# Performance work log

Measured on AMD Instinct MI355X. Metric: run time of the kernel, lower is better.

The kernel has to match this reference:

```python
"""Four layers of a bidirectional hybrid encoder trunk with adaLN conditioning.

Even layers: one sub-layer whose single combined input projection feeds two parallel
head groups, (A) a LongNet-style mixture of dilated sliding-window attentions with
rotary positions and (B) a short gated depthwise width-3 convolution. Each branch has
a SiLU gate path. The branch outputs are concatenated and go through one output
projection.
Odd layers: one sub-layer running (C), a chunked gMLP spatial-gating unit with a
128x128 position-mixing matrix per channel group and a SiLU gate path.
Every sub-layer: RMSNorm pre-norm, adaLN shift/scale from c, adaLN-gated residual add.
Then one final RMSNorm.

Inputs:  x (BATCH, SEQ, D_MODEL) float32, c (BATCH, D_MODEL) float32, plus per-layer
         parameters stacked over even layers (ab_*) and odd layers (sg_*).
Output:  (BATCH, SEQ, D_MODEL)
"""
import jax, jax.numpy as jnp
from jax import lax
import numpy as np

D_MODEL = 2048
BATCH = 4
SEQ = 4096
DEPTH = 4

HEAD_DIM = 128
A_WIDTH = D_MODEL // 2
A_HEADS = A_WIDTH // HEAD_DIM
DILATED_PATTERNS = ((128, 1), (512, 4), (2048, 16))
ATTN_BLOCK = 64
ROPE_THETA = 10000.0
NEG_INF = -1e30
B_WIDTH = D_MODEL // 2
B_CONV = 3
C_WIDTH = D_MODEL
C_GROUPS = 8
C_CHUNK = 128
AB_IN_WIDTH = 4 * A_WIDTH + 4 * B_WIDTH
SG_IN_WIDTH = 3 * C_WIDTH
N_EVEN = (DEPTH + 1) // 2
N_ODD = DEPTH // 2
EPS = 1e-6


def rms_norm(x, g):
    xf = x.astype(jnp.float32)
    y = xf * lax.rsqrt(jnp.mean(xf * xf, axis=-1, keepdims=True) + EPS)
    return (y * g.astype(jnp.float32)).astype(x.dtype)


def layer_norm(x, g, b):
    xf = x.astype(jnp.float32)
    mu = jnp.mean(xf, axis=-1, keepdims=True)
    xc = xf - mu
    y = xc * lax.rsqrt(jnp.mean(xc * xc, axis=-1, keepdims=True) + EPS)
    return (y * g.astype(jnp.float32) + b.astype(jnp.float32)).astype(x.dtype)


def ada_modulation(c, w_mod, b_mod):
    m = jax.nn.silu(c) @ w_mod + b_mod
    shift, scale, gate = jnp.split(m, 3, axis=-1)
    return shift[:, None, :], scale[:, None, :], gate[:, None, :]


def rope(t, pos):
    half = t.shape[-1] // 2
    inv = ROPE_THETA ** (-jnp.arange(half, dtype=jnp.float32) / half)
    ang = pos[:, None] * inv[None, :]
    cos = jnp.cos(ang)[None, :, None, :]
    sin = jnp.sin(ang)[None, :, None, :]
    tf = t.astype(jnp.float32)
    t1, t2 = tf[..., :half], tf[..., half:]
    out = jnp.concatenate([t1 * cos - t2 * sin, t2 * cos + t1 * sin], axis=-1)
    return out.astype(t.dtype)


def dilated_window_attention(q, k, v, dilation, radius):
    b, h, s, hd = q.shape
    sub_len = s // dilation
    n_blk = -(-sub_len // ATTN_BLOCK)
    lp = n_blk * ATTN_BLOCK
    pad = lp - sub_len

    def to_sub(t):
        return t.reshape(b, h, sub_len, dilation, hd).transpose(0, 1, 3, 2, 4)

    qs = jnp.pad(to_sub(q), ((0, 0), (0, 0), (0, 0), (0, pad), (0, 0)))
    qb = qs.reshape(b, h, dilation, n_blk, ATTN_BLOCK, hd)
    halo = ((0, 0), (0, 0), (0, 0), (ATTN_BLOCK, pad + ATTN_BLOCK), (0, 0))
    kp = jnp.pad(to_sub(k), halo)
    vp = jnp.pad(to_sub(v), halo)

    def band(t):
        return jnp.concatenate(
            [t[:, :, :, o:o + lp].reshape(b, h, dilation, n_blk, ATTN_BLOCK, hd)
             for o in (0, ATTN_BLOCK, 2 * ATTN_BLOCK)], axis=-2)

    kb, vb = band(kp), band(vp)
    blk = jnp.arange(n_blk)[:, None, None] * ATTN_BLOCK
    q_idx = blk + jnp.arange(ATTN_BLOCK)[None, :, None]
    k_idx = blk - ATTN_BLOCK + jnp.arange(3 * ATTN_BLOCK)[None, None, :]
    valid = (jnp.abs(q_idx - k_idx) <= radius) & (k_idx >= 0) & (k_idx < sub_len)

    scores = jnp.einsum('bhrnqd,bhrnkd->bhrnqk', qb, kb,
                        preferred_element_type=jnp.float32) * (hd ** -0.5)
    scores = jnp.where(valid, scores, NEG_INF)
    m = jnp.max(scores, axis=-1, keepdims=True)
    p = jnp.exp(scores - m)
    den = jnp.sum(p, axis=-1, keepdims=True)
    o = jnp.einsum('bhrnqk,bhrnkd->bhrnqd', p, vb.astype(jnp.float32)) / den
    lse = (m + jnp.log(den))[..., 0]
    o = o.reshape(b, h, dilation, lp, hd)[:, :, :, :sub_len]
    o = o.transpose(0, 1, 3, 2, 4).reshape(b, h, s, hd)
    lse = lse.reshape(b, h, dilation, lp)[..., :sub_len].transpose(0, 1, 3, 2).reshape(b, h, s)
    return o, lse


def dilated_mixture_attention(q, k, v):
    outs, lses = [], []
    for window, dilation in DILATED_PATTERNS:
        o, lse = dilated_window_attention(q, k, v, dilation, window // (2 * dilation))
        outs.append(o)
        lses.append(lse)
    w = jax.nn.softmax(jnp.stack(lses, axis=0), axis=0)
    return jnp.einsum('pbhs,pbhsd->bhsd', w, jnp.stack(outs, axis=0))


def short_conv(u, w):
    return lax.conv_general_dilated(
        u, w[:, None, :].astype(u.dtype), window_strides=(1,), padding=((1, 1),),
        dimension_numbers=('NWC', 'WIO', 'NWC'), feature_group_count=u.shape[-1])


def mixer_ab(h, w_in, conv_w, w_out):
    b, s, _ = h.shape
    proj = h @ w_in
    cuts = np.cumsum([A_WIDTH] * 4 + [B_WIDTH] * 3).tolist()
    q, k, v, z_a, u_b, g_b, g_c, z_b = jnp.split(proj, cuts, axis=-1)
    pos = jnp.arange(s, dtype=jnp.float32)
    q = rope(q.reshape(b, s, A_HEADS, HEAD_DIM), pos).transpose(0, 2, 1, 3)
    k = rope(k.reshape(b, s, A_HEADS, HEAD_DIM), pos).transpose(0, 2, 1, 3)
    v = v.reshape(b, s, A_HEADS, HEAD_DIM).transpose(0, 2, 1, 3)
    attn = dilated_mixture_attention(q, k, v)
    y_a = attn.transpose(0, 2, 1, 3).reshape(b, s, A_WIDTH).astype(h.dtype) * jax.nn.silu(z_a)
    y_b = g_b * short_conv(g_c * u_b, conv_w) * jax.nn.silu(z_b)
    return jnp.concatenate([y_a, y_b], axis=-1) @ w_out


def mixer_sgu(h, w_in, ln_g, ln_b, w_s, b_s, w_out):
    b, s, _ = h.shape
    u, v, z = jnp.split(h @ w_in, 3, axis=-1)
    u = jax.nn.gelu(u)
    v = layer_norm(jax.nn.gelu(v), ln_g, ln_b)
    v = v.reshape(b, s // C_CHUNK, C_CHUNK, C_GROUPS, C_WIDTH // C_GROUPS)
    mixed = jnp.einsum('gts,bnsgc->bntgc', w_s, v) + b_s.T[None, None, :, :, None]
    y = u * mixed.reshape(b, s, C_WIDTH) * jax.nn.silu(z)
    return y @ w_out


def setup_inputs(seed: int = 0) -> dict:
    key = jax.random.key(seed)
    ks = jax.random.split(key, 20)
    D = D_MODEL

    def nrm(k, shape, scale):
        return jax.random.normal(k, shape, jnp.float32) * scale

    return {
        'x': nrm(ks[0], (BATCH, SEQ, D), 1.0),
        'c': nrm(ks[1], (BATCH, D), 1.0),
        'ab_norm_g': 1.0 + nrm(ks[2], (N_EVEN, D), 0.02),
        'ab_w_mod': nrm(ks[3], (N_EVEN, D, 3 * D), 0.5 * D ** -0.5),
        'ab_b_mod': nrm(ks[4], (N_EVEN, 3 * D), 0.01),
        'ab_w_in': nrm(ks[5], (N_EVEN, D, AB_IN_WIDTH), D ** -0.5),
        'ab_conv_w': nrm(ks[6], (N_EVEN, B_CONV, B_WIDTH), B_CONV ** -0.5),
        'ab_w_out': nrm(ks[7], (N_EVEN, A_WIDTH + B_WIDTH, D), (A_WIDTH + B_WIDTH) ** -0.5),
        'sg_norm_g': 1.0 + nrm(ks[8], (N_ODD, D), 0.02),
        'sg_w_mod': nrm(ks[9], (N_ODD, D, 3 * D), 0.5 * D ** -0.5),
        'sg_b_mod': nrm(ks[10], (N_ODD, 3 * D), 0.01),
        'sg_w_in': nrm(ks[11], (N_ODD, D, SG_IN_WIDTH), D ** -0.5),
        'sg_ln_g': 1.0 + nrm(ks[12], (N_ODD, C_WIDTH), 0.02),
        'sg_ln_b': nrm(ks[13], (N_ODD, C_WIDTH), 0.01),
        'sg_w_s': nrm(ks[14], (N_ODD, C_GROUPS, C_CHUNK, C_CHUNK), C_CHUNK ** -0.5),
        'sg_b_s': 1.0 + nrm(ks[15], (N_ODD, C_GROUPS, C_CHUNK), 0.01),
        'sg_w_out': nrm(ks[16], (N_ODD, C_WIDTH, D), C_WIDTH ** -0.5),
        'final_norm_g': 1.0 + nrm(ks[17], (D,), 0.02),
    }


def reference(x, c, ab_norm_g, ab_w_mod, ab_b_mod, ab_w_in, ab_conv_w, ab_w_out,
              sg_norm_g, sg_w_mod, sg_b_mod, sg_w_in, sg_ln_g, sg_ln_b, sg_w_s, sg_b_s,
              sg_w_out, final_norm_g):
    for layer in range(DEPTH):
        i = layer // 2
        if layer % 2 == 0:
            shift, scale, gate = ada_modulation(c, ab_w_mod[i], ab_b_mod[i])
            h = rms_norm(x, ab_norm_g[i]) * (1.0 + scale) + shift
            out = mixer_ab(h, ab_w_in[i], ab_conv_w[i], ab_w_out[i])
        else:
            shift, scale, gate = ada_modulation(c, sg_w_mod[i], sg_b_mod[i])
            h = rms_norm(x, sg_norm_g[i]) * (1.0 + scale) + shift
            out = mixer_sgu(h, sg_w_in[i], sg_ln_g[i], sg_ln_b[i], sg_w_s[i], sg_b_s[i], sg_w_out[i])
        x = x + gate * out
    return rms_norm(x, final_norm_g)
```

## Files before the change

### kernel.hip

```cpp
#include <hip/hip_runtime.h>
#include <hip/hip_cooperative_groups.h>
#include <cstdio>
#include <cstdint>
namespace cg = cooperative_groups;
namespace pg8 {
#define PG8_LAS __attribute__((address_space(3)))
typedef unsigned short bf16_t;
typedef short bf16x8 __attribute__((ext_vector_type(8)));
typedef float f32x4 __attribute__((ext_vector_type(4)));
typedef unsigned u32x4 __attribute__((ext_vector_type(4)));
constexpr int BM = 256, BK = 64, HALF = 128, HTB = HALF * BK * 2  , STAGE_BYTES = 8 * HTB, NXCD = 8, WGM = 8;

__host__ __device__ __forceinline__ int lds_byte(int r, int c) { const int st = (r >> 4) * 2 + (c >> 5), rr = r & 15, cc = c & 31, ob = rr * 64 + cc * 2; return st * 1024 + (ob ^ (((ob >> 9) & 1) << 5)); }
__host__ __device__ __forceinline__ void stage_rc(int b, int& R, int& C) { const int st = b / 1024, sb = b % 1024, swz = sb ^ (((sb >> 9) & 1) << 5); R = (st >> 1) * 16 + swz / 64; C = (st & 1) * 32 + (swz % 64) / 2; }
__host__ __device__ __forceinline__ int perm32(int rho) { const int n = rho >> 4, i = rho & 15; return 8 * (i >> 2) + 4 * n + (i & 3); }

struct Unit { int pm, pn; };
struct Gemm { const bf16_t* A; const bf16_t* Bt; int M, N, K, pm_mask; };

struct StaticOrder {
    int nM, nN, nwg, G, c;
    __host__ __device__ void init(int M, int N, int G_, int c_) { nM = M / BM; nN = N / BM; nwg = nM * nN; G = G_; c = c_; }
    __host__ __device__ bool next(int i, Unit& u) const {
        const long L = (long)i * G + c; if (L >= nwg) return false;
// ... 108 lines not shown
#pragma unroll
                    for (int n = 0; n < 2; ++n) acc[a][b][m][n] = (f32x4){0.f, 0.f, 0.f, 0.f};
        cur = nxt; cA = nA; cB = nB; ++ui;
        if constexpr (ALIGN_EPI) { if (wr == 1) PG8_BAR; }
    }
    PG8_WAIT_V(0);
    if constexpr (!ALIGN_EPI) { if (wr == 0) PG8_BAR; }
    PG8_BAR;
    if constexpr (Epi::AFTER_DRAIN) { E.fused(acc, cur, wr, wc, fr, fq, lds, wid, lane); S.done(cur); }
#undef PG8_SA
#undef PG8_SB
#undef PG8_STAGE
#undef PG8_LDA
#undef PG8_LDB
#undef PG8_MMA
#undef PG8_WAIT_V
#undef PG8_WAIT_L
#undef PG8_BAR
#undef PG8_SCHED
}
}

#define LAS __attribute__((address_space(3)))
typedef unsigned short bf16_t;
typedef short bf16x8 __attribute__((ext_vector_type(8)));
typedef float f32x4 __attribute__((ext_vector_type(4)));
typedef float f32x16 __attribute__((ext_vector_type(16)));
typedef unsigned u32x4 __attribute__((ext_vector_type(4)));
typedef unsigned u32x2 __attribute__((ext_vector_type(2)));
typedef unsigned short u16x4 __attribute__((ext_vector_type(4)));

constexpr int DM = 2048, NB = 4, SEQ = 4096, MTOK = NB * SEQ;
constexpr int AW = 1024;
constexpr int N_AB = 8192, N_SG = 6144;
constexpr int NWAVES = 8, NTHR = 512;
constexpr int LDS_BYTES = 135168;
constexpr int LDS_XB = LDS_BYTES - 16;
constexpr float QSCALE = 0.08838834764831845f * 1.4426950408889634f;
constexpr float LN2F = 0.6931471805599453f;

constexpr size_t SZ_WAB_IN = (size_t)N_AB * DM * 2, SZ_WOUT = (size_t)DM * DM * 2, SZ_WSG_IN = (size_t)N_SG * DM * 2;
constexpr size_t WS_WAB_IN = 0;
constexpr size_t WS_WAB_OUT = WS_WAB_IN + 2 * SZ_WAB_IN;
constexpr size_t WS_WSG_IN = WS_WAB_OUT + 2 * SZ_WOUT;
constexpr size_t WS_WSG_OUT = WS_WSG_IN + 2 * SZ_WSG_IN;
constexpr size_t WS_WS = WS_WSG_OUT + 2 * SZ_WOUT;
constexpr size_t WS_MOD = WS_WS + (size_t)2 * 8 * 128 * 128 * 2;
constexpr size_t SZ_MOD = (size_t)4 * 4 * 6144 * 4;
constexpr size_t WS_BAR = WS_MOD + SZ_MOD;
constexpr size_t SZ_BAR = 16384;
constexpr size_t WS_ROPE = WS_BAR + SZ_BAR;
constexpr size_t WS_STATS = WS_ROPE + (size_t)2 * 4096 * 64 * 4;
constexpr size_t WS_H = WS_STATS + (size_t)MTOK * 32 * 8;
constexpr size_t SZ_ACT = (size_t)MTOK * DM * 2;
constexpr size_t WS_P = WS_H + SZ_ACT;
constexpr size_t SZ_A = (size_t)MTOK * AW * 2;
constexpr size_t WS_Q = WS_P, WS_K = WS_P + SZ_A, WS_V = WS_P + 2 * SZ_A, WS_SZA = WS_P + 3 * SZ_A, WS_PP = WS_P + 4 * SZ_A, WS_GZ = WS_P + 5 * SZ_A;
constexpr size_t WS_OP = WS_P + 6 * SZ_A;
constexpr size_t WS_LSE = WS_OP + 3 * SZ_A;
constexpr size_t WS_END = WS_LSE + (size_t)3 * MTOK * 8 * 4;
constexpr size_t WS_DL = WS_P;
constexpr size_t WS_UZ = WS_P, WS_GV = WS_P + SZ_ACT;

struct Params {
    const float* in[18];
    float* out;
    unsigned char* ws;
    int ph_lo, ph_hi;
};
__device__ __forceinline__ const float* inp(const Params& P, int i) { asm volatile("" : "+s"(i)); return P.in[i]; }
enum { I_X = 0, I_C, I_AB_NG, I_AB_WMOD, I_AB_BMOD, I_AB_WIN, I_AB_CONV, I_AB_WOUT, I_SG_NG, I_SG_WMOD, I_SG_BMOD, I_SG_WIN, I_SG_LNG, I_SG_LNB, I_SG_WS, I_SG_BS, I_SG_WOUT, I_FNG };

__device__ const double kInvFreq[64] = {
1.0, 0.8659643233600653, 0.7498942093324559, 0.6493816315762113, 0.5623413251903491, 0.4869675251658631, 0.4216965034285822, 0.3651741272548377, 0.31622776601683794, 0.27384196342643613, 0.23713737056616552, 0.2053525026457146, 0.1778279410038923, 0.1539926526059492, 0.1333521432163324, 0.11547819846894582, 0.1, 0.08659643233600653, 0.07498942093324558, 0.06493816315762113, 0.05623413251903491, 0.04869675251658631, 0.042169650342858224, 0.03651741272548377, 0.03162277660168379, 0.027384196342643614, 0.023713737056616554, 0.02053525026457146, 0.01778279410038923, 0.01539926526059492, 0.01333521432163324, 0.011547819846894581, 0.01, 0.008659643233600654, 0.007498942093324558, 0.006493816315762113, 0.005623413251903491, 0.004869675251658631, 0.004216965034285823, 0.003651741272548377, 0.0031622776601683794, 0.0027384196342643613, 0.0023713737056616554, 0.002053525026457146, 0.0017782794100389228, 0.001539926526059492, 0.001333521432163324, 0.0011547819846894581, 0.001, 0.0008659643233600654, 0.0007498942093324559, 0.0006493816315762113, 0.0005623413251903491, 0.0004869675251658631, 0.00042169650342858224, 0.0003651741272548377, 0.00031622776601683794, 0.0002738419634264361, 0.00023713737056616554, 0.0002053525026457146, 0.00017782794100389227, 0.0001539926526059492, 0.0001333521432163324, 0.00011547819846894582};

__device__ __forceinline__ unsigned pk2(float lo, float hi) { unsigned r; asm("v_cvt_pk_bf16_f32 %0, %1, %2" : "=v"(r) : "v"(lo), "v"(hi)); return r; }
__device__ __forceinline__ float bf_lo(unsigned u) { return __uint_as_float(u << 16); }
__device__ __forceinline__ float bf_hi(unsigned u) { return __uint_as_float(u & 0xffff0000u); }
__device__ __forceinline__ float fexp2(float x) { return __builtin_amdgcn_exp2f(x); }
__device__ __forceinline__ float frcp(float x) { return __builtin_amdgcn_rcpf(x); }
__device__ __forceinline__ float silu_f(float x) { return x * frcp(1.f + fexp2(-1.4426950408889634f * x)); }
__device__ __forceinline__ float gelu_f(float x) { const float u = 0.7978845608028654f * (x + 0.044715f * x * x * x); return x * frcp(1.f + fexp2(-2.885390081777927f * u)); }
__device__ __forceinline__ float gelu_silu_f(float u, float z) { const float t = 0.7978845608028654f * (u + 0.044715f * u * u * u); return u * z * frcp((1.f + fexp2(-2.885390081777927f * t)) * (1.f + fexp2(-1.4426950408889634f * z))); }
__device__ __forceinline__ size_t hm(size_t row, int g) { return ((row >> 12) * 8 + g) * SEQ + (row & (SEQ - 1)); }
__device__ __forceinline__ float wave_sum(float v) {
#pragma unroll
    for (int o = 1; o < 64; o <<= 1) v += __shfl_xor(v, o);
    return v;
}
__device__ __forceinline__ void lds_wait() { asm volatile("s_waitcnt lgkmcnt(0)" ::: "memory"); }
__device__ __forceinline__ unsigned off_b(unsigned row, unsigned ch) { return 256u * row + 16u * (ch ^ (((row & 3) << 2) | ((row >> 2) & 3))); }
__device__ __forceinline__ u16x4 tr_read(unsigned lds_addr) { u16x4 r; asm volatile("ds_read_b64_tr_b16 %0, %1\n\ts_waitcnt lgkmcnt(0)" : "=&v"(r) : "v"(lds_addr) : "memory"); return r; }
__device__ __forceinline__ bf16x8 cat4(u16x4 a, u16x4 b) { bf16x8 r; r[0] = a[0]; r[1] = a[1]; r[2] = a[2]; r[3] = a[3]; r[4] = b[0]; r[5] = b[1]; r[6] = b[2]; r[7] = b[3]; return r; }

using pg8::Unit;
__device__ __forceinline__ void st8(bf16_t* p, const float (&v)[8]) { u32x4 w; w.x = pk2(v[0], v[1]); w.y = pk2(v[2], v[3]); w.z = pk2(v[4], v[5]); w.w = pk2(v[6], v[7]); *(u32x4*)p = w; }

struct EpiAB1 {
    static constexpr bool PERM = true, AFTER_DRAIN = false;
    bf16_t *q, *k, *v, *sza, *pp, *gz; const float *cosT, *sinT;
    __device__ __forceinline__ void operator()(const f32x4 (&acc)[2][2][4][2], const Unit& u, int wr, int wc, int fr, int fq) const {
        const int row0 = u.pm * 256 + wr * 64 + fr, pn = u.pn;
        if (pn < 8) {
            bf16_t* dst = pn < 4 ? q : k; const float sc = pn < 4 ? QSCALE : 1.f;
            const int head = (pn & 3) * 2 + (wc >> 1), i0 = 32 * (wc & 1) + 8 * fq;
#pragma unroll
            for (int ai = 0; ai < 2; ++ai)
#pragma unroll
                for (int m = 0; m < 4; ++m) {
                    const int row = row0 + ai * 128 + m * 16, pos = row & (SEQ - 1);
                    const f32x4* cp = (const f32x4*)(cosT + pos * 64 + i0); const f32x4* sp = (const f32x4*)(sinT + pos * 64 + i0);
                    const f32x4 c0 = cp[0], c1 = cp[1], s0 = sp[0], s1 = sp[1];
                    float o1[8], o2[8];
#pragma unroll
                    for (int j = 0; j < 4; ++j) {
                        const float a0 = acc[ai][0][m][0][j], b0 = acc[ai][1][m][0][j], a1 = acc[ai][0][m][1][j], b1 = acc[ai][1][m][1][j];
                        o1[j] = (a0 * c0[j] - b0 * s0[j]) * sc; o2[j] = (b0 * c0[j] + a0 * s0[j]) * sc;
                        o1[4 + j] = (a1 * c1[j] - b1 * s1[j]) * sc; o2[4 + j] = (b1 * c1[j] + a1 * s1[j]) * sc;
                    }
                    bf16_t* rp = dst + hm(row, head) * 128 + i0;
                    st8(rp, o1); st8(rp + 64, o2);
                }
        } else if (pn < 16) {
            const bool isv = pn < 12; bf16_t* dst = isv ? v : sza; const int dim = wc * 32 + 8 * fq;
#pragma unroll
            for (int ai = 0; ai < 2; ++ai)
#pragma unroll
                for (int m = 0; m < 4; ++m) {
                    const size_t row = row0 + ai * 128 + m * 16;
#pragma unroll
                    for (int bj = 0; bj < 2; ++bj) { float o[8];
#pragma unroll
                        for (int j = 0; j < 4; ++j) { const float a = acc[ai][bj][m][0][j], b = acc[ai][bj][m][1][j]; o[j] = isv ? a : silu_f(a); o[4 + j] = isv ? b : silu_f(b); }
                        st8(dst + hm(row, (pn & 3) * 2 + bj) * 128 + dim, o); }
                }
        } else {
            const bool isp = wc < 2; bf16_t* dst = isp ? pp : gz; const int grp = (pn - 16) >> 1, dim = ((pn - 16) & 1) * 64 + (wc & 1) * 32 + 8 * fq;
#pragma unroll
            for (int ai = 0; ai < 2; ++ai)
#pragma unroll
                for (int m = 0; m < 4; ++m) { float o[8];
#pragma unroll
                    for (int j = 0; j < 4; ++j) { const float a0 = acc[ai][0][m][0][j], b0 = acc[ai][1][m][0][j], a1 = acc[ai][0][m][1][j], b1 = acc[ai][1][m][1][j];
                        o[j] = isp ? a0 * b0 : a0 * silu_f(b0); o[4 + j] = isp ? a1 * b1 : a1 * silu_f(b1); }
                    st8(dst + hm(row0 + ai * 128 + m * 16, grp) * 128 + dim, o); }
        }
    }
};
struct EpiSG1 {
    static constexpr bool PERM = true, AFTER_DRAIN = false;
    bf16_t *uz, *gv; float* stats;
    __device__ __forceinline__ void operator()(const f32x4 (&acc)[2][2][4][2], const Unit& u, int wr, int wc, int fr, int fq) const {
        const int row0 = u.pm * 256 + wr * 64 + fr, pn = u.pn;
        if (pn < 16) {
            const int colt = pn * 128 + wc * 32 + 8 * fq;
#pragma unroll
            for (int ai = 0; ai < 2; ++ai)
#pragma unroll
                for (int m = 0; m < 4; ++m) { float o[8];
#pragma unroll
                    for (int j = 0; j < 4; ++j) { o[j] = gelu_silu_f(acc[ai][0][m][0][j], acc[ai][1][m][0][j]); o[4 + j] = gelu_silu_f(acc[ai][0][m][1][j], acc[ai][1][m][1][j]); }
                    st8(uz + (size_t)(row0 + ai * 128 + m * 16) * DM + colt, o); }
        } else {
            const int colt = (pn - 16) * 256 + wc * 32 + 8 * fq;
#pragma unroll
            for (int ai = 0; ai < 2; ++ai)
#pragma unroll
                for (int m = 0; m < 4; ++m) { const int row = row0 + ai * 128 + m * 16; float s1 = 0.f, s2 = 0.f;
#pragma unroll
                    for (int bj = 0; bj < 2; ++bj) { float o[8];
#pragma unroll
                        for (int j = 0; j < 4; ++j) { o[j] = gelu_f(acc[ai][bj][m][0][j]); o[4 + j] = gelu_f(acc[ai][bj][m][1][j]); }
#pragma unroll
                        for (int j = 0; j < 8; ++j) { s1 += o[j]; s2 += o[j] * o[j]; }
                        st8(gv + (size_t)row * DM + colt + bj * 128, o); }
                    s1 += __shfl_xor(s1, 16); s2 += __shfl_xor(s2, 16); s1 += __shfl_xor(s1, 32); s2 += __shfl_xor(s2, 32);
                    if (fq == 0) { float2 w; w.x = s1; w.y = s2; *(float2*)(stats + ((size_t)row * 32 + (pn - 16) * 4 + wc) * 2) = w; }
                }
        }
    }
};
struct EpiDelta {
    static constexpr bool PERM = true, AFTER_DRAIN = false;
    bf16_t* dl; const float* gate;
    __device__ __forceinline__ void operator()(const f32x4 (&acc)[2][2][4][2], const Unit& u, int wr, int wc, int fr, int fq) const {
        if (!dl) return;
        const int row0 = u.pm * 256 + wr * 64 + fr, col0 = u.pn * 256 + wc * 32 + 8 * fq;
        const float* gp = gate + (size_t)(u.pm >> 4) * 6144 + col0;
        f32x4 g[2][2];
#pragma unroll
        for (int bj = 0; bj < 2; ++bj)
#pragma unroll
            for (int n = 0; n < 2; ++n) g[bj][n] = *(const f32x4*)(gp + bj * 128 + n * 4);
#pragma unroll
        for (int ai = 0; ai < 2; ++ai)
#pragma unroll
            for (int m = 0; m < 4; ++m) { bf16_t* rp = dl + (size_t)(row0 + ai * 128 + m * 16) * DM + col0;
#pragma unroll
                for (int bj = 0; bj < 2; ++bj) { float o[8];
#pragma unroll
                    for (int j = 0; j < 4; ++j) { o[j] = g[bj][0][j] * acc[ai][bj][m][0][j]; o[4 + j] = g[bj][1][j] * acc[ai][bj][m][1][j]; }
                    st8(rp + bj * 128, o); } }
    }
};

__device__ __forceinline__ int src_col_ab_in(int n) { const int tile = n >> 8, rho = n & 255;
    if (tile < 8) { const int bj = rho >> 7, w = rho & 127; return tile * 256 + (w >> 6) * 128 + bj * 64 + (w & 63); }
    if (tile < 16) return n;
    return 4096 + (rho >> 6) * 1024 + 64 * (tile - 16) + (rho & 63); }
__device__ __forceinline__ int src_col_sg_in(int n) { const int tile = n >> 8, rho = n & 255;
    if (tile < 16) return rho < 128 ? 128 * tile + rho : 4096 + 128 * tile + (rho - 128);
    return 2048 + (tile - 16) * 256 + rho; }
__device__ __forceinline__ void p0_transpose_item(const float* W, int N, bf16_t* WT, int k0, int n0, int nsrc0, LAS float* scr, int lane) {
    float t[32];
    const float* wp = W + (size_t)(k0 + (lane >> 5)) * N + nsrc0 + (lane & 31);
#pragma unroll
    for (int i = 0; i < 32; ++i) t[i] = wp[(size_t)(2 * i) * N];
#pragma unroll
    for (int i = 0; i < 32; ++i) scr[(2 * i + (lane >> 5)) * 33 + (lane & 31)] = t[i];
    lds_wait();
    const int c = lane & 7;
#pragma unroll
    for (int j = 0; j < 4; ++j) { const int n = (lane >> 3) + 8 * j; const LAS float* s = scr + (8 * c) * 33 + n;
        u32x4 o; o.x = pk2(s[0 * 33], s[1 * 33]); o.y = pk2(s[2 * 33], s[3 * 33]); o.z = pk2(s[4 * 33], s[5 * 33]); o.w = pk2(s[6 * 33], s[7 * 33]);
        *(u32x4*)(WT + (size_t)(n0 + n) * DM + k0 + 8 * c) = o; }
    lds_wait();
}
__device__ __forceinline__ void phase_prologue(const Params& P, LAS unsigned char* lds) {
    int tid_ = threadIdx.x; asm volatile("" : "+v"(tid_));
    const int tid = tid_, lane = tid & 63, wave = __builtin_amdgcn_readfirstlane(tid >> 6);
    const int gw = blockIdx.x * NWAVES + wave, NGW = gridDim.x * NWAVES;
    LAS float* scr = (LAS float*)(lds + wave * 8704);
    unsigned char* ws = P.ws; asm volatile("" : "+s"(ws));
    constexpr int IT_AB_IN = N_AB, IT_OUT = DM, IT_SG_IN = N_SG;
    constexpr int IT_TOTAL = 2 * (IT_AB_IN + IT_OUT + IT_SG_IN + IT_OUT);
#ifndef PROBE_PRO
#define PROBE_PRO 1
#endif
    for (int rep_ = 0; rep_ < PROBE_PRO; ++rep_)
    for (int it = gw; it < IT_TOTAL; it += NGW) {
        int r = it; const float* W; bf16_t* WT; int N, kind;
        if (r < 2 * IT_AB_IN) { const int i = r / IT_AB_IN; r -= i * IT_AB_IN; N = N_AB; kind = 0; W = inp(P, I_AB_WIN) + (size_t)i * DM * N_AB; WT = (bf16_t*)(ws + WS_WAB_IN + i * SZ_WAB_IN); }
        else if ((r -= 2 * IT_AB_IN) < 2 * IT_OUT) { const int i = r / IT_OUT; r -= i * IT_OUT; N = DM; kind = 2; W = inp(P, I_AB_WOUT) + (size_t)i * DM * DM; WT = (bf16_t*)(ws + WS_WAB_OUT + i * SZ_WOUT); }
        else if ((r -= 2 * IT_OUT) < 2 * IT_SG_IN) { const int i = r / IT_SG_IN; r -= i * IT_SG_IN; N = N_SG; kind = 1; W = inp(P, I_SG_WIN) + (size_t)i * DM * N_SG; WT = (bf16_t*)(ws + WS_WSG_IN + i * SZ_WSG_IN); }
        else { r -= 2 * IT_SG_IN; const int i = r / IT_OUT; r -= i * IT_OUT; N = DM; kind = 2; W = inp(P, I_SG_WOUT) + (size_t)i * DM * DM; WT = (bf16_t*)(ws + WS_WSG_OUT + i * SZ_WOUT); }
        const int nblk = N / 32, kb = r / nblk, nb = r % nblk, n0 = nb * 32;
        const int ns = kind == 0 ? src_col_ab_in(n0) : (kind == 1 ? src_col_sg_in(n0) : n0);
        p0_transpose_item(W, N, WT, kb * 64, n0, ns, scr, lane);
    }
    float* mod = (float*)(ws + WS_MOD);
    LAS unsigned char* red = lds + 71680;
    for (int it = blockIdx.x; it < 4 * 8 * 24; it += gridDim.x) {
        const int L = it / 192, r = it % 192, kq = r / 24, cgp = r % 24, col = cgp * 256 + 4 * lane, k0 = kq * 256 + wave * 32;
        const float* W = (L & 1) ? inp(P, I_SG_WMOD) + (size_t)(L >> 1) * DM * 6144 : inp(P, I_AB_WMOD) + (size_t)(L >> 1) * DM * 6144;
        const float* bm = (L & 1) ? inp(P, I_SG_BMOD) + (L >> 1) * 6144 : inp(P, I_AB_BMOD) + (L >> 1) * 6144;
        float sc[4];
#pragma unroll
        for (int b = 0; b < 4; ++b) sc[b] = silu_f(inp(P, I_C)[b * DM + k0 + (lane & 31)]);
        f32x4 a[4];
#pragma unroll
        for (int b = 0; b < 4; ++b) a[b] = (f32x4){0.f, 0.f, 0.f, 0.f};
        const float* wp = W + (size_t)k0 * 6144 + col;
#pragma unroll
        for (int kk = 0; kk < 32; ++kk) { const f32x4 w = *(const f32x4*)(wp + (size_t)kk * 6144);
#pragma unroll
            for (int b = 0; b < 4; ++b) a[b] += __shfl(sc[b], kk) * w; }
        if (kq == 0 && wave == 0) { const f32x4 bv = *(const f32x4*)(bm + col);
#pragma unroll
            for (int b = 0; b < 4; ++b) a[b] += bv; }
#pragma unroll
        for (int b = 0; b < 4; ++b) *(LAS f32x4*)(red + ((wave * 4 + b) * 64 + lane) * 16) = a[b];
        __syncthreads();
#pragma unroll
        for (int q = 0; q < 2; ++q) { const int o = tid + 512 * q, b = o >> 8, c = o & 255; float s = 0.f;
#pragma unroll
            for (int w = 0; w < 8; ++w) s += *(const LAS float*)(red + ((w * 4 + b) * 64 + (c >> 2)) * 16 + (c & 3) * 4);
            atomicAdd(mod + ((size_t)L * 4 + b) * 6144 + cgp * 256 + c, s); }
        __syncthreads();
    }
    float* cosT = (float*)(ws + WS_ROPE); float* sinT = cosT + 4096 * 64;
    bf16_t* wsb = (bf16_t*)(ws + WS_WS);
    for (int idx = blockIdx.x * NTHR + tid; idx < 4096 * 64; idx += gridDim.x * NTHR) {
        const int pos = idx >> 6, i = idx & 63;
        const double rev = (double)pos * kInvFreq[i] * 0.15915494309189535;
        const float fr = (float)(rev - floor(rev));
        cosT[idx] = __builtin_amdgcn_cosf(fr); sinT[idx] = __builtin_amdgcn_sinf(fr);
        const float w0 = inp(P, I_SG_WS)[idx];
        wsb[idx] = (bf16_t)(pk2(w0, 0.f) & 0xffffu);
    }
}

__device__ __forceinline__ void phase_norm(const float* xin, const bf16_t* dl, float* xout, const float* g, const float* mod  , bf16_t* h) {
    int tid_ = threadIdx.x; asm volatile("" : "+v"(tid_));
    const int lane = tid_ & 63, wave = __builtin_amdgcn_readfirstlane(tid_ >> 6);
    const int NW = gridDim.x * NWAVES;
    for (int row0 = blockIdx.x * NWAVES + wave; row0 < MTOK; row0 += 2 * NW) {
        f32x4 v[2][8]; u32x2 d[2][8];
#pragma unroll
        for (int q = 0; q < 2; ++q) { const int row = row0 + q * NW; const f32x4* xr = (const f32x4*)(xin + (size_t)row * DM) + lane;
#pragma unroll
            for (int j = 0; j < 8; ++j) v[q][j] = xr[64 * j];
            if (dl) { const u32x2* dr = (const u32x2*)(dl + (size_t)row * DM) + lane;
#pragma unroll
                for (int j = 0; j < 8; ++j) d[q][j] = dr[64 * j]; } }
#pragma unroll
        for (int q = 0; q < 2; ++q) { const int row = row0 + q * NW; float s = 0.f;
            if (dl) {
#pragma unroll
                for (int j = 0; j < 8; ++j) { v[q][j].x += bf_lo(d[q][j].x); v[q][j].y += bf_hi(d[q][j].x); v[q][j].z += bf_lo(d[q][j].y); v[q][j].w += bf_hi(d[q][j].y); } }
            if (xout) { f32x4* xo = (f32x4*)(xout + (size_t)row * DM) + lane;
#pragma unroll
                for (int j = 0; j < 8; ++j) xo[64 * j] = v[q][j]; }
#pragma unroll
            for (int j = 0; j < 8; ++j) s += (v[q][j].x * v[q][j].x + v[q][j].y * v[q][j].y) + (v[q][j].z * v[q][j].z + v[q][j].w * v[q][j].w);
            const float rstd = 1.f / sqrtf(wave_sum(s) * (1.f / DM) + 1e-6f);
            const float* mb = mod + (size_t)(row >> 12) * 6144;
            u32x2* o8 = (u32x2*)(h + (size_t)row * DM) + lane;
#pragma unroll
            for (int j = 0; j < 8; ++j) { const int c = 4 * lane + 256 * j;
                const f32x4 gg = *(const f32x4*)(g + c), sh = *(const f32x4*)(mb + c), sc = *(const f32x4*)(mb + 2048 + c);
                const f32x4 y = v[q][j] * rstd * gg * (1.f + sc) + sh;
                u32x2 w; w.x = pk2(y.x, y.y); w.y = pk2(y.z, y.w); o8[64 * j] = w; } }
    }
}
__device__ __forceinline__ void phase_final(const float* xin, const bf16_t* dl, const float* g, float* out) {
    int tid_ = threadIdx.x; asm volatile("" : "+v"(tid_));
    const int lane = tid_ & 63, wave = __builtin_amdgcn_readfirstlane(tid_ >> 6);
    const int NW = gridDim.x * NWAVES;
    for (int row0 = blockIdx.x * NWAVES + wave; row0 < MTOK; row0 += 2 * NW) {
        f32x4 v[2][8]; u32x2 d[2][8];
#pragma unroll
        for (int q = 0; q < 2; ++q) { const int row = row0 + q * NW; const f32x4* xr = (const f32x4*)(xin + (size_t)row * DM) + lane; const u32x2* dr = (const u32x2*)(dl + (size_t)row * DM) + lane;
#pragma unroll
            for (int j = 0; j < 8; ++j) { v[q][j] = xr[64 * j]; d[q][j] = dr[64 * j]; } }
#pragma unroll
        for (int q = 0; q < 2; ++q) { const int row = row0 + q * NW; float s = 0.f;
#pragma unroll
            for (int j = 0; j < 8; ++j) { v[q][j].x += bf_lo(d[q][j].x); v[q][j].y += bf_hi(d[q][j].x); v[q][j].z += bf_lo(d[q][j].y); v[q][j].w += bf_hi(d[q][j].y);
                s += (v[q][j].x * v[q][j].x + v[q][j].y * v[q][j].y) + (v[q][j].z * v[q][j].z + v[q][j].w * v[q][j].w); }
            const float rstd = 1.f / sqrtf(wave_sum(s) * (1.f / DM) + 1e-6f);
            f32x4* o = (f32x4*)(out + (size_t)row * DM) + lane;
#pragma unroll
            for (int j = 0; j < 8; ++j) o[64 * j] = v[q][j] * rstd * *(const f32x4*)(g + 4 * lane + 256 * j); }
    }
}

#define MFMA32(a, b, c) __builtin_amdgcn_mfma_f32_32x32x16_bf16((a), (b), (c), 0, 0, 0)
__device__ __forceinline__ void phase_attn_items(const Params& P, LAS unsigned char* lds) {
    unsigned char* ws = P.ws; asm volatile("" : "+s"(ws));
    int tid_ = threadIdx.x; asm volatile("" : "+v"(tid_));
    const int tid = tid_, wave = __builtin_amdgcn_readfirstlane(tid >> 6);
    const bf16_t* Q = (const bf16_t*)(ws + WS_Q); const bf16_t* Kb = (const bf16_t*)(ws + WS_K); const bf16_t* Vb = (const bf16_t*)(ws + WS_V);
    bf16_t* OpB = (bf16_t*)(ws + WS_OP); float* LseB = (float*)(ws + WS_LSE);
    const bool xmap = gridDim.x == 256;
    for (int it = 0; it < (xmap ? 6 : (3 * 512 + (int)gridDim.x - 1) / (int)gridDim.x); ++it) {
        int lane = tid & 63; asm volatile("" : "+v"(lane));
        int pat, b, hh, rc;
        if (xmap) { const int g = it * 32 + (blockIdx.x >> 3), pair = 4 * (blockIdx.x & 7) + g / 48, within = g % 48; pat = within >> 4; rc = within & 15; b = pair >> 3; hh = pair & 7; }
        else { const int item = it * gridDim.x + blockIdx.x; if (item >= 3 * 512) break; pat = item >> 9; const int rem = item & 511; b = rem >> 7; hh = (rem >> 4) & 7; rc = rem & 15; }
        const int dlog = 2 * pat, r = pat == 0 ? 0 : (pat == 1 ? rc >> 2 : rc), ch8 = pat == 0 ? rc : (pat == 1 ? rc & 3 : 0);
        const int ntile = (SEQ >> dlog) >> 5, ql = lane & 31, h = lane >> 5;
        const size_t rowbase = (size_t)b * SEQ;
        const size_t hbase = ((size_t)b * 8 + hh) * SEQ;
#define TILE_BASE(P_, T_) ((const char*)(P_) + (hbase + ((size_t)(32 * (T_)) << dlog) + r) * 256)
        const int trow = (tid >> 4) & 31, tch = tid & 15;
        const unsigned roff = (unsigned)((trow << dlog) * 128 + tch * 8) * 2u;
        const unsigned loff = off_b(trow, tch);
        u32x4 kk[12];
#pragma unroll
        for (int i = 0; i < 12; ++i) { const int T = 8 * ch8 - 2 + i; if (T >= 0 && T < ntile) kk[i] = *(const u32x4*)(TILE_BASE(Kb, T) + roff); else kk[i] = (u32x4){0u, 0u, 0u, 0u}; }
        const int qt = 8 * ch8 + wave;
        const size_t qpos = ((size_t)(32 * qt + ql) << dlog) + r, qrow = rowbase + qpos;
        bf16x8 qf[8];
        { const bf16_t* Qp = Q + (hbase + qpos) * 128 + 8 * h;
#pragma unroll
          for (int ks = 0; ks < 8; ++ks) qf[ks] = *(const bf16x8*)(Qp + 16 * ks); }
#pragma unroll
        for (int i = 0; i < 12; ++i) *(LAS u32x4*)(lds + i * 8192 + loff) = kk[i];
        u32x4 vv[12];
#pragma unroll
        for (int i = 0; i < 12; ++i) { const int T = 8 * ch8 - 2 + i; if (T >= 0 && T < ntile) vv[i] = *(const u32x4*)(TILE_BASE(Vb, T) + roff); else vv[i] = (u32x4){0u, 0u, 0u, 0u}; }
        __syncthreads();
        f32x16 S[5];
#pragma unroll
        for (int kt = 0; kt < 5; ++kt) {
            const int T = qt + kt - 2; const bool tv = (T >= 0) && (T < ntile);
            f32x16 s;
#pragma unroll
            for (int i = 0; i < 16; ++i) s[i] = 0.f;
            if (tv) {
                const LAS unsigned char* kl = lds + (wave + kt) * 8192;
                bf16x8 kf[8];
#pragma unroll
                for (int ks = 0; ks < 8; ++ks) kf[ks] = *(const LAS bf16x8*)(kl + off_b(ql, 2 * ks + h));
#pragma unroll
                for (int ks = 0; ks < 8; ++ks) s = MFMA32(kf[ks], qf[ks], s);
            }
            S[kt] = s;
        }
        float mx = -1e30f;
#pragma unroll
        for (int kt = 0; kt < 5; ++kt) {
            const int T = qt + kt - 2; const bool tv = (T >= 0) && (T < ntile);
#pragma unroll
            for (int i = 0; i < 16; ++i) {
                const int kl_ = (i & 3) + 8 * (i >> 2) + 4 * h;
                const bool valid = tv && (kt == 0 ? (kl_ >= ql) : (kt == 4 ? (kl_ <= ql) : true));
                const float sv = valid ? S[kt][i] : -1e30f; S[kt][i] = sv; mx = fmaxf(mx, sv);
            }
        }
        mx = fmaxf(mx, __shfl_xor(mx, 32));
        float sum = 0.f;
        u32x4 pf[5][2];
#pragma unroll
        for (int kt = 0; kt < 5; ++kt) {
            float p[16];
#pragma unroll
            for (int i = 0; i < 16; ++i) { p[i] = fexp2(S[kt][i] - mx); sum += p[i]; }
#pragma unroll
            for (int s = 0; s < 2; ++s) { pf[kt][s].x = pk2(p[8 * s + 0], p[8 * s + 1]); pf[kt][s].y = pk2(p[8 * s + 2], p[8 * s + 3]); pf[kt][s].z = pk2(p[8 * s + 4], p[8 * s + 5]); pf[kt][s].w = pk2(p[8 * s + 6], p[8 * s + 7]); }
        }
        sum += __shfl_xor(sum, 32);
        __syncthreads();
#pragma unroll
        for (int i = 0; i < 12; ++i) *(LAS u32x4*)(lds + i * 8192 + loff) = vv[i];
        __syncthreads();
        f32x16 O[4];
#pragma unroll
        for (int c = 0; c < 4; ++c)
#pragma unroll
            for (int i = 0; i < 16; ++i) O[c][i] = 0.f;
        const unsigned blk = (lane >> 4) & 1, qq = (lane & 15) >> 2, pq = lane & 3;
        unsigned va[4][2];
#pragma unroll
        for (int c = 0; c < 4; ++c)
#pragma unroll
            for (int t = 0; t < 2; ++t) va[c][t] = (unsigned)(size_t)lds + wave * 8192 + off_b(8 * t + 4 * h + qq, 4 * c + 2 * blk + (pq >> 1)) + 8 * (pq & 1);
#pragma unroll
        for (int kt = 0; kt < 5; ++kt) {
            const int T = qt + kt - 2; const bool tv = (T >= 0) && (T < ntile);
            if (tv) {
                u16x4 t00, t01, t10, t11, t20, t21, t30, t31, u00, u01, u10, u11, u20, u21, u30, u31;
                asm volatile("s_waitcnt lgkmcnt(0)\n\t"
                             "ds_read_b64_tr_b16 %0, %16\n\tds_read_b64_tr_b16 %1, %17\n\tds_read_b64_tr_b16 %2, %18\n\tds_read_b64_tr_b16 %3, %19\n\t"
                             "ds_read_b64_tr_b16 %4, %20\n\tds_read_b64_tr_b16 %5, %21\n\tds_read_b64_tr_b16 %6, %22\n\tds_read_b64_tr_b16 %7, %23\n\t"
                             "ds_read_b64_tr_b16 %8, %16 offset:4096\n\tds_read_b64_tr_b16 %9, %17 offset:4096\n\tds_read_b64_tr_b16 %10, %18 offset:4096\n\tds_read_b64_tr_b16 %11, %19 offset:4096\n\t"
                             "ds_read_b64_tr_b16 %12, %20 offset:4096\n\tds_read_b64_tr_b16 %13, %21 offset:4096\n\tds_read_b64_tr_b16 %14, %22 offset:4096\n\tds_read_b64_tr_b16 %15, %23 offset:4096\n\t"
                             "s_waitcnt lgkmcnt(0)"
                             : "=&v"(t00), "=&v"(t01), "=&v"(t10), "=&v"(t11), "=&v"(t20), "=&v"(t21), "=&v"(t30), "=&v"(t31),
                               "=&v"(u00), "=&v"(u01), "=&v"(u10), "=&v"(u11), "=&v"(u20), "=&v"(u21), "=&v"(u30), "=&v"(u31)
                             : "v"(va[0][0] + kt * 8192), "v"(va[0][1] + kt * 8192), "v"(va[1][0] + kt * 8192), "v"(va[1][1] + kt * 8192),
                               "v"(va[2][0] + kt * 8192), "v"(va[2][1] + kt * 8192), "v"(va[3][0] + kt * 8192), "v"(va[3][1] + kt * 8192) : "memory");
                const bf16x8 p0 = __builtin_bit_cast(bf16x8, pf[kt][0]), p1 = __builtin_bit_cast(bf16x8, pf[kt][1]);
                O[0] = MFMA32(cat4(t00, t01), p0, O[0]); O[1] = MFMA32(cat4(t10, t11), p0, O[1]); O[2] = MFMA32(cat4(t20, t21), p0, O[2]); O[3] = MFMA32(cat4(t30, t31), p0, O[3]);
                O[0] = MFMA32(cat4(u00, u01), p1, O[0]); O[1] = MFMA32(cat4(u10, u11), p1, O[1]); O[2] = MFMA32(cat4(u20, u21), p1, O[2]); O[3] = MFMA32(cat4(u30, u31), p1, O[3]);
            }
        }
        const float inv = 1.f / sum;
        bf16_t* op = OpB + (size_t)pat * MTOK * AW + (hbase + qpos) * 128 + 4 * h;
#pragma unroll
        for (int c = 0; c < 4; ++c)
#pragma unroll
            for (int g = 0; g < 4; ++g) { u32x2 w; w.x = pk2(O[c][4 * g] * inv, O[c][4 * g + 1] * inv); w.y = pk2(O[c][4 * g + 2] * inv, O[c][4 * g + 3] * inv);
                *(u32x2*)(op + 32 * c + 8 * g) = w; }
        if (h == 0) LseB[(size_t)pat * MTOK * 8 + qrow * 8 + hh] = (mx + __builtin_amdgcn_logf(sum)) * LN2F;
        __syncthreads();
#undef TILE_BASE
    }
}

__device__ __forceinline__ void phase_combine(const Params& P, int layer_i) {
    unsigned char* ws = P.ws; asm volatile("" : "+s"(ws));
    int tid_ = threadIdx.x; asm volatile("" : "+v"(tid_));
    const int tid2 = tid_;
    const bf16_t* sza = (const bf16_t*)(ws + WS_SZA); const bf16_t* pp = (const bf16_t*)(ws + WS_PP); const bf16_t* gz = (const bf16_t*)(ws + WS_GZ);
    const bf16_t* Op = (const bf16_t*)(ws + WS_OP); const float* Lse = (const float*)(ws + WS_LSE); bf16_t* Y = (bf16_t*)(ws + WS_H);
    const float* cw = inp(P, I_AB_CONV) + (size_t)layer_i * 3 * AW;
    for (int item = blockIdx.x; item < NB * 8 * 8; item += gridDim.x) {
        const int b = item >> 6, hh = (item >> 3) & 7, seg = item & 7, s0 = seg * 512;
        const int cl = tid2 & 15, col = hh * 128 + cl * 8;
        float w0[8], w1[8], w2[8];
#pragma unroll
        for (int e = 0; e < 8; ++e) { w0[e] = cw[col + e]; w1[e] = cw[AW + col + e]; w2[e] = cw[2 * AW + col + e]; }
#pragma unroll 2
        for (int pass = 0; pass < 16; ++pass) {
            const int pos = s0 + pass * 32 + (tid2 >> 4); const size_t row = (size_t)b * SEQ + pos;
            const float l0 = Lse[row * 8 + hh], l1 = Lse[(size_t)MTOK * 8 + row * 8 + hh], l2 = Lse[(size_t)2 * MTOK * 8 + row * 8 + hh];
            const float lm = fmaxf(l0, fmaxf(l1, l2));
            float e0 = fexp2((l0 - lm) * 1.4426950408889634f), e1 = fexp2((l1 - lm) * 1.4426950408889634f), e2 = fexp2((l2 - lm) * 1.4426950408889634f);
            const float ei = 1.f / (e0 + e1 + e2); e0 *= ei; e1 *= ei; e2 *= ei;
            const size_t hx = hm(row, hh) * 128 + cl * 8;
            const u32x4 a0 = *(const u32x4*)(Op + hx), a1 = *(const u32x4*)(Op + (size_t)MTOK * AW + hx), a2 = *(const u32x4*)(Op + (size_t)2 * MTOK * AW + hx);
            const u32x4 zz = *(const u32x4*)(sza + hx);
            u32x4 ya;
#pragma unroll
            for (int e = 0; e < 4; ++e) {
                const float lo = (e0 * bf_lo(a0[e]) + e1 * bf_lo(a1[e]) + e2 * bf_lo(a2[e])) * bf_lo(zz[e]);
                const float hi = (e0 * bf_hi(a0[e]) + e1 * bf_hi(a1[e]) + e2 * bf_hi(a2[e])) * bf_hi(zz[e]);
                ya[e] = pk2(lo, hi); }
            *(u32x4*)(Y + row * DM + col) = ya;
            const u32x4 pc = *(const u32x4*)(pp + hx);
            u32x4 pm = (u32x4){0u, 0u, 0u, 0u}, pn = (u32x4){0u, 0u, 0u, 0u};
            if (pos > 0) pm = *(const u32x4*)(pp + hx - 128);
            if (pos < SEQ - 1) pn = *(const u32x4*)(pp + hx + 128);
            const u32x4 gg = *(const u32x4*)(gz + hx);
            u32x4 yb;
#pragma unroll
            for (int e = 0; e < 4; ++e) {
                const float lo = bf_lo(gg[e]) * (w0[2 * e] * bf_lo(pm[e]) + w1[2 * e] * bf_lo(pc[e]) + w2[2 * e] * bf_lo(pn[e]));
                const float hi = bf_hi(gg[e]) * (w0[2 * e + 1] * bf_hi(pm[e]) + w1[2 * e + 1] * bf_hi(pc[e]) + w2[2 * e + 1] * bf_hi(pn[e]));
                yb[e] = pk2(lo, hi); }
            *(u32x4*)(Y + row * DM + AW + col) = yb;
        }
    }
}

constexpr int SG_A = 0, SG_B = 32768, SG_MIX_STRIDE = 1040, SG_STATS = 128 * SG_MIX_STRIDE;
__device__ __forceinline__ void phase_sgu(const Params& P, LAS unsigned char* lds, int layer_i) {
    unsigned char* ws = P.ws; asm volatile("" : "+s"(ws));
    int tid_ = threadIdx.x; asm volatile("" : "+v"(tid_));
    const int tid = tid_, lane = tid & 63, wave = __builtin_amdgcn_readfirstlane(tid >> 6);
    const bf16_t* uz = (const bf16_t*)(ws + WS_UZ); const bf16_t* gv = (const bf16_t*)(ws + WS_GV); const float* stats = (const float*)(ws + WS_STATS);
    const bf16_t* wsb = (const bf16_t*)(ws + WS_WS) + (size_t)layer_i * 8 * 128 * 128;
    const float* lng = inp(P, I_SG_LNG) + layer_i * DM; const float* lnb = inp(P, I_SG_LNB) + layer_i * DM; const float* bs = inp(P, I_SG_BS) + layer_i * 8 * 128;
    bf16_t* Y = (bf16_t*)(ws + WS_H);
    LAS float* st = (LAS float*)(lds + SG_STATS);
    const unsigned lbase = (unsigned)(size_t)lds;
    for (int item = blockIdx.x; item < (MTOK / 128) * 8; item += gridDim.x) {
        const int cn = item >> 3, g = item & 7; const size_t row0 = (size_t)cn * 128;
        { const int rr = tid >> 2, part = tid & 3; const float2* sp = (const float2*)stats + (row0 + rr) * 32 + part * 8; float s1 = 0.f, s2 = 0.f;
#pragma unroll
          for (int i = 0; i < 8; ++i) { const float2 v = sp[i]; s1 += v.x; s2 += v.y; }
          s1 += __shfl_xor(s1, 1); s2 += __shfl_xor(s2, 1); s1 += __shfl_xor(s1, 2); s2 += __shfl_xor(s2, 2);
          const float mu = s1 * (1.f / DM), var = fmaxf(s2 * (1.f / DM) - mu * mu, 0.f);
          if (part == 0) { st[2 * rr] = mu; st[2 * rr + 1] = 1.f / sqrtf(var + 1e-6f); } }
#pragma unroll
        for (int i = 0; i < 4; ++i) { const int n = tid + 512 * i, row = n >> 4, ch = n & 15;
            *(LAS u32x4*)(lds + SG_A + off_b(row, ch)) = *(const u32x4*)(wsb + ((size_t)g * 128 + row) * 128 + ch * 8); }
        __syncthreads();
#pragma unroll
        for (int i = 0; i < 8; ++i) { const int n = tid + 512 * i, row = n >> 5, cc = n & 31, c0 = g * 256 + cc * 8;
            const u32x4 v = *(const u32x4*)(gv + (row0 + row) * DM + c0);
            const float mu = st[2 * row], rs = st[2 * row + 1];
            const f32x4 g0 = *(const f32x4*)(lng + c0), g1 = *(const f32x4*)(lng + c0 + 4), b0 = *(const f32x4*)(lnb + c0), b1 = *(const f32x4*)(lnb + c0 + 4);
            u32x4 o;
            o.x = pk2((bf_lo(v.x) - mu) * rs * g0.x + b0.x, (bf_hi(v.x) - mu) * rs * g0.y + b0.y); o.y = pk2((bf_lo(v.y) - mu) * rs * g0.z + b0.z, (bf_hi(v.y) - mu) * rs * g0.w + b0.w);
            o.z = pk2((bf_lo(v.z) - mu) * rs * g1.x + b1.x, (bf_hi(v.z) - mu) * rs * g1.y + b1.y); o.w = pk2((bf_lo(v.w) - mu) * rs * g1.z + b1.z, (bf_hi(v.w) - mu) * rs * g1.w + b1.w);
            *(LAS u32x4*)(lds + SG_B + (cc >> 4) * 32768 + off_b(row, cc & 15)) = o; }
        __syncthreads();
        const unsigned h = lane >> 5, blk = (lane >> 4) & 1, qq = (lane & 15) >> 2, pp = lane & 3;
        const unsigned bimg = lbase + SG_B + (wave >> 2) * 32768; const int ct = wave & 3;
        bf16x8 bf[8];
#pragma unroll
        for (int ks = 0; ks < 8; ++ks) {
            const u16x4 t0 = tr_read(bimg + off_b(16 * ks + 8 * h + qq, 4 * ct + 2 * blk + (pp >> 1)) + 8 * (pp & 1));
            const u16x4 t1 = tr_read(bimg + off_b(16 * ks + 8 * h + 4 + qq, 4 * ct + 2 * blk + (pp >> 1)) + 8 * (pp & 1));
            bf[ks] = cat4(t0, t1); }
        f32x16 acc[4];
#pragma unroll
        for (int tt = 0; tt < 4; ++tt) {
#pragma unroll
            for (int i = 0; i < 16; ++i) acc[tt][i] = 0.f;
#pragma unroll
            for (int ks = 0; ks < 8; ++ks) { const bf16x8 af = *(const LAS bf16x8*)(lds + SG_A + off_b(32 * tt + (lane & 31), 2 * ks + h)); acc[tt] = MFMA32(af, bf[ks], acc[tt]); }
        }
        __syncthreads();
#pragma unroll
        for (int tt = 0; tt < 4; ++tt)
#pragma unroll
            for (int i = 0; i < 16; ++i) { const int t = 32 * tt + (i & 3) + 8 * (i >> 2) + 4 * h;
                *(LAS float*)(lds + t * SG_MIX_STRIDE + (32 * wave + (lane & 31)) * 4) = acc[tt][i] + bs[g * 128 + t]; }
        __syncthreads();
#pragma unroll
        for (int i = 0; i < 8; ++i) { const int n = tid + 512 * i, row = n >> 5, cc = n & 31;
            const f32x4 m0 = *(const LAS f32x4*)(lds + row * SG_MIX_STRIDE + cc * 32), m1 = *(const LAS f32x4*)(lds + row * SG_MIX_STRIDE + cc * 32 + 16);
            const size_t o = (row0 + row) * DM + g * 256 + cc * 8;
            const u32x4 u = *(const u32x4*)(uz + o);
            u32x4 y; y.x = pk2(bf_lo(u.x) * m0.x, bf_hi(u.x) * m0.y); y.y = pk2(bf_lo(u.y) * m0.z, bf_hi(u.y) * m0.w); y.z = pk2(bf_lo(u.z) * m1.x, bf_hi(u.z) * m1.y); y.w = pk2(bf_lo(u.w) * m1.z, bf_hi(u.w) * m1.w);
            *(u32x4*)(Y + o) = y; }
        __syncthreads();
    }
}

#define XB_TMO      128
#define XB_XCNT(j)  (256  + 64 * (j))
#define XB_XSUB(j)  (1280 + 64 * (j))
#define XB_XGEN(j)  (2304 + 64 * (j))
#define XB_TOP      3328
// ... 182 lines not shown
```

Baseline: 2.956 ms.

## Store Q/K/V and branch intermediates token-major instead of head-major

Intermediate buffers (q, k, v, gate, conv inputs, attention partial outputs) move from a head-major layout to a row-major token layout with stride AW. The producer epilogue, the dilated attention tile loads and the combine phase are all rewritten to index the new layout. The RMSNorm row loops also clamp the load row and break on out-of-range rows, which guards against reading past the end. In the new layout the attention K/Q loads are strided by AW per token rather than contiguous per head, which may hurt coalescing in the attention phase, while the combine reads become contiguous across heads.

After: 2.973 ms, median of 2. No clear change (+0.6%).

```diff
diff --git a/kernel.hip b/kernel.hip
--- a/kernel.hip
+++ b/kernel.hip
@@ -214,7 +214,6 @@
 __device__ __forceinline__ float silu_f(float x) { return x * frcp(1.f + fexp2(-1.4426950408889634f * x)); }
 __device__ __forceinline__ float gelu_f(float x) { const float u = 0.7978845608028654f * (x + 0.044715f * x * x * x); return x * frcp(1.f + fexp2(-2.885390081777927f * u)); }
 __device__ __forceinline__ float gelu_silu_f(float u, float z) { const float t = 0.7978845608028654f * (u + 0.044715f * u * u * u); return u * z * frcp((1.f + fexp2(-2.885390081777927f * t)) * (1.f + fexp2(-1.4426950408889634f * z))); }
-__device__ __forceinline__ size_t hm(size_t row, int g) { return ((row >> 12) * 8 + g) * SEQ + (row & (SEQ - 1)); }
 __device__ __forceinline__ float wave_sum(float v) {
 #pragma unroll
     for (int o = 1; o < 64; o <<= 1) v += __shfl_xor(v, o);
@@ -250,24 +249,24 @@
                         o1[j] = (a0 * c0[j] - b0 * s0[j]) * sc; o2[j] = (b0 * c0[j] + a0 * s0[j]) * sc;
                         o1[4 + j] = (a1 * c1[j] - b1 * s1[j]) * sc; o2[4 + j] = (b1 * c1[j] + a1 * s1[j]) * sc;
                     }
-                    bf16_t* rp = dst + hm(row, head) * 128 + i0;
+                    bf16_t* rp = dst + (size_t)row * AW + head * 128 + i0;
                     st8(rp, o1); st8(rp + 64, o2);
                 }
         } else if (pn < 16) {
-            const bool isv = pn < 12; bf16_t* dst = isv ? v : sza; const int dim = wc * 32 + 8 * fq;
+            const bool isv = pn < 12; bf16_t* dst = isv ? v : sza; const int colt = (pn & 3) * 256 + wc * 32 + 8 * fq;
 #pragma unroll
             for (int ai = 0; ai < 2; ++ai)
 #pragma unroll
                 for (int m = 0; m < 4; ++m) {
-                    const size_t row = row0 + ai * 128 + m * 16;
+                    bf16_t* rp = dst + (size_t)(row0 + ai * 128 + m * 16) * AW + colt;
 #pragma unroll
                     for (int bj = 0; bj < 2; ++bj) { float o[8];
 #pragma unroll
                         for (int j = 0; j < 4; ++j) { const float a = acc[ai][bj][m][0][j], b = acc[ai][bj][m][1][j]; o[j] = isv ? a : silu_f(a); o[4 + j] = isv ? b : silu_f(b); }
-                        st8(dst + hm(row, (pn & 3) * 2 + bj) * 128 + dim, o); }
+                        st8(rp + bj * 128, o); }
                 }
         } else {
-            const bool isp = wc < 2; bf16_t* dst = isp ? pp : gz; const int grp = (pn - 16) >> 1, dim = ((pn - 16) & 1) * 64 + (wc & 1) * 32 + 8 * fq;
+            const bool isp = wc < 2; bf16_t* dst = isp ? pp : gz; const int colt = (pn - 16) * 64 + (wc & 1) * 32 + 8 * fq;
 #pragma unroll
             for (int ai = 0; ai < 2; ++ai)
 #pragma unroll
@@ -275,7 +274,7 @@
 #pragma unroll
                     for (int j = 0; j < 4; ++j) { const float a0 = acc[ai][0][m][0][j], b0 = acc[ai][1][m][0][j], a1 = acc[ai][0][m][1][j], b1 = acc[ai][1][m][1][j];
                         o[j] = isp ? a0 * b0 : a0 * silu_f(b0); o[4 + j] = isp ? a1 * b1 : a1 * silu_f(b1); }
-                    st8(dst + hm(row0 + ai * 128 + m * 16, grp) * 128 + dim, o); }
+                    st8(dst + (size_t)(row0 + ai * 128 + m * 16) * AW + colt, o); }
         }
     }
 };
@@ -429,7 +428,7 @@
     for (int row0 = blockIdx.x * NWAVES + wave; row0 < MTOK; row0 += 2 * NW) {
         f32x4 v[2][8]; u32x2 d[2][8];
 #pragma unroll
-        for (int q = 0; q < 2; ++q) { const int row = row0 + q * NW; const f32x4* xr = (const f32x4*)(xin + (size_t)row * DM) + lane;
+        for (int q = 0; q < 2; ++q) { const int row = min(row0 + q * NW, MTOK - 1); const f32x4* xr = (const f32x4*)(xin + (size_t)row * DM) + lane;
 #pragma unroll
             for (int j = 0; j < 8; ++j) v[q][j] = xr[64 * j];
             if (dl) { const u32x2* dr = (const u32x2*)(dl + (size_t)row * DM) + lane;
@@ -437,6 +436,7 @@
                 for (int j = 0; j < 8; ++j) d[q][j] = dr[64 * j]; } }
 #pragma unroll
         for (int q = 0; q < 2; ++q) { const int row = row0 + q * NW; float s = 0.f;
+            if (row >= MTOK) break;
             if (dl) {
 #pragma unroll
                 for (int j = 0; j < 8; ++j) { v[q][j].x += bf_lo(d[q][j].x); v[q][j].y += bf_hi(d[q][j].x); v[q][j].z += bf_lo(d[q][j].y); v[q][j].w += bf_hi(d[q][j].y); } }
@@ -462,11 +462,12 @@
     for (int row0 = blockIdx.x * NWAVES + wave; row0 < MTOK; row0 += 2 * NW) {
         f32x4 v[2][8]; u32x2 d[2][8];
 #pragma unroll
-        for (int q = 0; q < 2; ++q) { const int row = row0 + q * NW; const f32x4* xr = (const f32x4*)(xin + (size_t)row * DM) + lane; const u32x2* dr = (const u32x2*)(dl + (size_t)row * DM) + lane;
+        for (int q = 0; q < 2; ++q) { const int row = min(row0 + q * NW, MTOK - 1); const f32x4* xr = (const f32x4*)(xin + (size_t)row * DM) + lane; const u32x2* dr = (const u32x2*)(dl + (size_t)row * DM) + lane;
 #pragma unroll
             for (int j = 0; j < 8; ++j) { v[q][j] = xr[64 * j]; d[q][j] = dr[64 * j]; } }
 #pragma unroll
         for (int q = 0; q < 2; ++q) { const int row = row0 + q * NW; float s = 0.f;
+            if (row >= MTOK) break;
 #pragma unroll
             for (int j = 0; j < 8; ++j) { v[q][j].x += bf_lo(d[q][j].x); v[q][j].y += bf_hi(d[q][j].x); v[q][j].z += bf_lo(d[q][j].y); v[q][j].w += bf_hi(d[q][j].y);
                 s += (v[q][j].x * v[q][j].x + v[q][j].y * v[q][j].y) + (v[q][j].z * v[q][j].z + v[q][j].w * v[q][j].w); }
@@ -493,18 +494,18 @@
         const int dlog = 2 * pat, r = pat == 0 ? 0 : (pat == 1 ? rc >> 2 : rc), ch8 = pat == 0 ? rc : (pat == 1 ? rc & 3 : 0);
         const int ntile = (SEQ >> dlog) >> 5, ql = lane & 31, h = lane >> 5;
         const size_t rowbase = (size_t)b * SEQ;
-        const size_t hbase = ((size_t)b * 8 + hh) * SEQ;
-#define TILE_BASE(P_, T_) ((const char*)(P_) + (hbase + ((size_t)(32 * (T_)) << dlog) + r) * 256)
+        const size_t hb = (size_t)hh * 256;
+#define TILE_BASE(P_, T_) ((const char*)(P_) + (rowbase + ((size_t)(32 * (T_)) << dlog) + r) * (AW * 2) + hb)
         const int trow = (tid >> 4) & 31, tch = tid & 15;
-        const unsigned roff = (unsigned)((trow << dlog) * 128 + tch * 8) * 2u;
+        const unsigned roff = (unsigned)((trow << dlog) * AW + tch * 8) * 2u;
         const unsigned loff = off_b(trow, tch);
         u32x4 kk[12];
 #pragma unroll
         for (int i = 0; i < 12; ++i) { const int T = 8 * ch8 - 2 + i; if (T >= 0 && T < ntile) kk[i] = *(const u32x4*)(TILE_BASE(Kb, T) + roff); else kk[i] = (u32x4){0u, 0u, 0u, 0u}; }
         const int qt = 8 * ch8 + wave;
-        const size_t qpos = ((size_t)(32 * qt + ql) << dlog) + r, qrow = rowbase + qpos;
+        const size_t qrow = rowbase + ((size_t)(32 * qt + ql) << dlog) + r;
         bf16x8 qf[8];
-        { const bf16_t* Qp = Q + (hbase + qpos) * 128 + 8 * h;
+        { const bf16_t* Qp = Q + qrow * AW + hh * 128 + 8 * h;
 #pragma unroll
           for (int ks = 0; ks < 8; ++ks) qf[ks] = *(const bf16x8*)(Qp + 16 * ks); }
 #pragma unroll
@@ -589,7 +590,7 @@
             }
         }
         const float inv = 1.f / sum;
-        bf16_t* op = OpB + (size_t)pat * MTOK * AW + (hbase + qpos) * 128 + 4 * h;
+        bf16_t* op = OpB + (size_t)pat * MTOK * AW + qrow * AW + hh * 128 + 4 * h;
 #pragma unroll
         for (int c = 0; c < 4; ++c)
 #pragma unroll
@@ -621,9 +622,8 @@
             const float lm = fmaxf(l0, fmaxf(l1, l2));
             float e0 = fexp2((l0 - lm) * 1.4426950408889634f), e1 = fexp2((l1 - lm) * 1.4426950408889634f), e2 = fexp2((l2 - lm) * 1.4426950408889634f);
             const float ei = 1.f / (e0 + e1 + e2); e0 *= ei; e1 *= ei; e2 *= ei;
-            const size_t hx = hm(row, hh) * 128 + cl * 8;
-            const u32x4 a0 = *(const u32x4*)(Op + hx), a1 = *(const u32x4*)(Op + (size_t)MTOK * AW + hx), a2 = *(const u32x4*)(Op + (size_t)2 * MTOK * AW + hx);
-            const u32x4 zz = *(const u32x4*)(sza + hx);
+            const u32x4 a0 = *(const u32x4*)(Op + row * AW + col), a1 = *(const u32x4*)(Op + (size_t)MTOK * AW + row * AW + col), a2 = *(const u32x4*)(Op + (size_t)2 * MTOK * AW + row * AW + col);
+            const u32x4 zz = *(const u32x4*)(sza + row * AW + col);
             u32x4 ya;
 #pragma unroll
             for (int e = 0; e < 4; ++e) {
@@ -631,11 +631,11 @@
                 const float hi = (e0 * bf_hi(a0[e]) + e1 * bf_hi(a1[e]) + e2 * bf_hi(a2[e])) * bf_hi(zz[e]);
                 ya[e] = pk2(lo, hi); }
             *(u32x4*)(Y + row * DM + col) = ya;
-            const u32x4 pc = *(const u32x4*)(pp + hx);
+            const u32x4 pc = *(const u32x4*)(pp + row * AW + col);
             u32x4 pm = (u32x4){0u, 0u, 0u, 0u}, pn = (u32x4){0u, 0u, 0u, 0u};
-            if (pos > 0) pm = *(const u32x4*)(pp + hx - 128);
-            if (pos < SEQ - 1) pn = *(const u32x4*)(pp + hx + 128);
-            const u32x4 gg = *(const u32x4*)(gz + hx);
+            if (pos > 0) pm = *(const u32x4*)(pp + (row - 1) * AW + col);
+            if (pos < SEQ - 1) pn = *(const u32x4*)(pp + (row + 1) * AW + col);
+            const u32x4 gg = *(const u32x4*)(gz + row * AW + col);
             u32x4 yb;
 #pragma unroll
             for (int e = 0; e < 4; ++e) {
```
